# Kernel tuning notes

Measured on AMD Instinct MI355X. Metric: run time of the kernel, lower is better.

Reference implementation:

```python
import jax, jax.numpy as jnp
from jax import lax

D_MODEL = 1024
BATCH = 4
SEQ = 8192
DEPTH = 1

N_META = 16
HEAD_DIM = 64
SB_HEADS = D_MODEL // (2 * HEAD_DIM)
RW_HEADS = D_MODEL // (2 * HEAD_DIM)
SB_WIDTH = SB_HEADS * HEAD_DIM
RW_WIDTH = RW_HEADS * HEAD_DIM
DECAY_LORA = 64
AAA_LORA = 64
GATE_LORA = 128
RW_SHIFT_WIDTH = 3 * RW_WIDTH + DECAY_LORA + AAA_LORA + GATE_LORA
P_IN = 3 * SB_WIDTH + RW_SHIFT_WIDTH + 2 * D_MODEL
D_FF = -(-8 * D_MODEL // (3 * 256)) * 256
Q_BLOCK = 128
RMS_EPS = 1e-6
GN_EPS = 64e-5


def rms_norm(x, g):
    xf = x.astype(jnp.float32)
    y = xf * lax.rsqrt(jnp.mean(xf * xf, axis=-1, keepdims=True) + RMS_EPS)
    return (y * g.astype(jnp.float32)).astype(x.dtype)


def token_shift(p, mu):
    prev = jnp.pad(p, ((0, 0), (1, 0), (0, 0)))[:, :-1]
    return p + mu * (prev - p)


def sb_block(q_blk, q_pos, k, v):
    T = k.shape[2]
    z = jnp.einsum('bhqd,bhsd->bhqs', q_blk, k).astype(jnp.float32) * (HEAD_DIM ** -0.5)
    visible = jnp.arange(T)[None, :] < q_pos[:, None]
    neg_log_1m_beta = jnp.where(visible, jax.nn.softplus(z), 0.0)
    between = lax.cumsum(neg_log_1m_beta, axis=3, reverse=True) - neg_log_1m_beta
    weights = jnp.where(visible, jnp.exp(jax.nn.log_sigmoid(z) - between), 0.0)
    return jnp.einsum('bhqs,bhsd->bhqd', weights.astype(v.dtype), v)


def stick_breaking_attention(q, k, v):
    B, T, _ = q.shape
    S = T - N_META
    nb = S // Q_BLOCK
    to_heads = lambda t: t.reshape(B, T, SB_HEADS, HEAD_DIM).transpose(0, 2, 1, 3)
    q, k, v = to_heads(q), to_heads(k), to_heads(v)
    lead = sb_block(q[:, :, :N_META], jnp.arange(N_META), k, v)
    qb = q[:, :, N_META:].reshape(B, SB_HEADS, nb, Q_BLOCK, HEAD_DIM).transpose(2, 0, 1, 3, 4)
    starts = N_META + Q_BLOCK * jnp.arange(nb)
    body = lambda args: sb_block(args[0], args[1] + jnp.arange(Q_BLOCK), k, v)
    out = lax.map(body, (qb, starts))
    out = out.transpose(1, 2, 0, 3, 4).reshape(B, SB_HEADS, S, HEAD_DIM)
    o = jnp.concatenate([lead, out], axis=2)
    return o.transpose(0, 2, 1, 3).reshape(B, T, SB_WIDTH)


def rwkv7_scan(r, decay, k, v, kk, a):
    B, T, H, N = r.shape

    def step(S, inp):
        r_t, w_t, k_t, v_t, kk_t, a_t = inp
        sa = jnp.einsum('bhvk,bhk->bhv', S, -kk_t)
        S = (S * w_t[:, :, None, :] + sa[..., None] * (kk_t * a_t)[:, :, None, :]
             + v_t[..., None] * k_t[:, :, None, :])
        y = jnp.einsum('bhvk,bhk->bhv', S, r_t)
        return S, y

    xs = tuple(jnp.moveaxis(t, 1, 0) for t in (r, decay, k, v, kk, a))
    S0 = jnp.zeros((B, H, N, N), jnp.float32)
    _, ys = lax.scan(step, S0, xs)
    return jnp.moveaxis(ys, 0, 1)


def rwkv7_time_mix(r, k, v, xw, xa, xg, decay_up, decay_base, aaa_up, aaa_base, gate_up,
                   k_k, k_a, r_k, ln_gain, ln_bias):
    B, T, _ = r.shape
    f32 = jnp.float32
    heads = lambda t: t.astype(f32).reshape(B, T, RW_HEADS, HEAD_DIM)
    w_log = -jax.nn.softplus(-(decay_base + jnp.tanh(xw) @ decay_up)) - 0.5
    decay = jnp.exp(-jnp.exp(w_log.astype(f32)))
    a = jax.nn.sigmoid(aaa_base + xa @ aaa_up)
    g = jax.nn.sigmoid(xg) @ gate_up
    kk = heads(k * k_k)
    kk = kk / jnp.maximum(jnp.sqrt(jnp.sum(kk * kk, axis=-1, keepdims=True)), 1e-12)
    k = k * (1.0 + (a - 1.0) * k_a)
    rh, kh, vh, ah = heads(r), heads(k), heads(v), heads(a)
    y = rwkv7_scan(rh, heads(decay), kh, vh, kk, ah)
    mu = jnp.mean(y, axis=-1, keepdims=True)
    var = jnp.mean(jnp.square(y - mu), axis=-1, keepdims=True)
    y = ((y - mu) * lax.rsqrt(var + GN_EPS)).reshape(B, T, RW_WIDTH)
    y = y * ln_gain.astype(f32) + ln_bias.astype(f32)
    bonus = jnp.sum(rh * kh * r_k.astype(f32), axis=-1, keepdims=True) * vh
    y = (y + bonus.reshape(B, T, RW_WIDTH)) * g.astype(f32)
    return y.astype(r.dtype)


def setup_inputs(seed: int = 0) -> dict:
    key = jax.random.key(seed)
    ks = jax.random.split(key, 26)
    nrm = lambda k, shape, s: jax.random.normal(k, shape, jnp.float32) * s
    L = DEPTH
    return {
        'x': nrm(ks[0], (BATCH, SEQ, D_MODEL), 1.0),
        'meta_tokens': nrm(ks[1], (N_META, D_MODEL), 1.0),
        'norm_mix_pre': 1.0 + nrm(ks[2], (L, D_MODEL), 0.05),
        'norm_mix_post': 1.0 + nrm(ks[3], (L, D_MODEL), 0.05),
        'w_in': nrm(ks[4], (L, D_MODEL, P_IN), D_MODEL ** -0.5),
        'rw_shift_mu': jax.random.uniform(ks[5], (L, RW_SHIFT_WIDTH), jnp.float32),
        'rw_decay_up': nrm(ks[6], (L, DECAY_LORA, RW_WIDTH), 0.5 * DECAY_LORA ** -0.5),
        'rw_decay_base': jax.random.uniform(ks[7], (L, RW_WIDTH), jnp.float32, -6.0, -1.0),
        'rw_aaa_up': nrm(ks[8], (L, AAA_LORA, RW_WIDTH), AAA_LORA ** -0.5),
        'rw_aaa_base': nrm(ks[9], (L, RW_WIDTH), 0.1),
        'rw_gate_up': nrm(ks[10], (L, GATE_LORA, RW_WIDTH), GATE_LORA ** -0.5),
        'rw_k_k': 0.85 + nrm(ks[11], (L, RW_WIDTH), 0.1),
        'rw_k_a': 1.0 + nrm(ks[12], (L, RW_WIDTH), 0.1),
        'rw_r_k': nrm(ks[13], (L, RW_HEADS, HEAD_DIM), 0.1),
        'rw_ln_gain': 1.0 + nrm(ks[14], (L, RW_WIDTH), 0.05),
        'rw_ln_bias': nrm(ks[15], (L, RW_WIDTH), 0.02),
        'w_branch_sb': nrm(ks[16], (L, SB_WIDTH, D_MODEL), SB_WIDTH ** -0.5),
        'w_branch_rw': nrm(ks[17], (L, RW_WIDTH, D_MODEL), RW_WIDTH ** -0.5),
        'w_out': nrm(ks[18], (L, D_MODEL, D_MODEL), D_MODEL ** -0.5),
        'norm_ffn_pre': 1.0 + nrm(ks[19], (L, D_MODEL), 0.05),
        'norm_ffn_post': 1.0 + nrm(ks[20], (L, D_MODEL), 0.05),
        'w_ffn_gate': nrm(ks[21], (L, D_MODEL, D_FF), D_MODEL ** -0.5),
        'w_ffn_up': nrm(ks[22], (L, D_MODEL, D_FF), D_MODEL ** -0.5),
        'w_ffn_down': nrm(ks[23], (L, D_FF, D_MODEL), D_FF ** -0.5),
    }


def reference(x, meta_tokens, norm_mix_pre, norm_mix_post, w_in, rw_shift_mu, rw_decay_up,
              rw_decay_base, rw_aaa_up, rw_aaa_base, rw_gate_up, rw_k_k, rw_k_a, rw_r_k,
              rw_ln_gain, rw_ln_bias, w_branch_sb, w_branch_rw, w_out, norm_ffn_pre,
              norm_ffn_post, w_ffn_gate, w_ffn_up, w_ffn_down):
    B = x.shape[0]
    meta = jnp.broadcast_to(meta_tokens[None].astype(x.dtype), (B, N_META, D_MODEL))
    h = jnp.concatenate([meta, x], axis=1)
    cut = [3 * SB_WIDTH, 3 * SB_WIDTH + RW_SHIFT_WIDTH, 3 * SB_WIDTH + RW_SHIFT_WIDTH + D_MODEL]
    rw_cut = [RW_WIDTH, 2 * RW_WIDTH, 3 * RW_WIDTH, 3 * RW_WIDTH + DECAY_LORA,
              3 * RW_WIDTH + DECAY_LORA + AAA_LORA]
    for l in range(DEPTH):
        u = rms_norm(h, norm_mix_pre[l]) @ w_in[l]
        u_sb, u_rw, gate_sb, gate_rw = jnp.split(u, cut, axis=-1)
        sq, sk, sv = jnp.split(u_sb, 3, axis=-1)
        o_sb = stick_breaking_attention(sq, sk, sv)
        u_rw = token_shift(u_rw, rw_shift_mu[l])
        rr, rk, rv, rxw, rxa, rxg = jnp.split(u_rw, rw_cut, axis=-1)
        o_rw = rwkv7_time_mix(rr, rk, rv, rxw, rxa, rxg, rw_decay_up[l], rw_decay_base[l],
                              rw_aaa_up[l], rw_aaa_base[l], rw_gate_up[l], rw_k_k[l], rw_k_a[l],
                              rw_r_k[l], rw_ln_gain[l], rw_ln_bias[l])
        merged = (jax.nn.sigmoid(gate_sb) * (o_sb @ w_branch_sb[l])
                  + jax.nn.sigmoid(gate_rw) * (o_rw @ w_branch_rw[l]))
        h = h + rms_norm(merged @ w_out[l], norm_mix_post[l])
        f = rms_norm(h, norm_ffn_pre[l])
        f = (jax.nn.silu(f @ w_ffn_gate[l]) * (f @ w_ffn_up[l])) @ w_ffn_down[l]
        h = h + rms_norm(f, norm_ffn_post[l])
    return h[:, N_META:]
```

## Files before the change

### kernel.hip

```cpp
#include <hip/hip_runtime.h>
#include <hip/hip_cooperative_groups.h>
#include <cstdio>
#include <cstdint>
#include <type_traits>
namespace cg = cooperative_groups;

#ifndef MULTI_LAUNCH
#define MULTI_LAUNCH 0
#endif

typedef unsigned short bf16_t;
typedef short bf16x8 __attribute__((ext_vector_type(8)));
typedef float f32x4 __attribute__((ext_vector_type(4)));
typedef float f32x2 __attribute__((ext_vector_type(2)));
typedef unsigned u32x2 __attribute__((ext_vector_type(2)));
typedef unsigned u32x4 __attribute__((ext_vector_type(4)));
typedef _Float16 h16x2 __attribute__((ext_vector_type(2)));
typedef _Float16 h16x4 __attribute__((ext_vector_type(4)));
typedef _Float16 h16x8 __attribute__((ext_vector_type(8)));

constexpr int D = 1024, NB = 4, SEQ = 8192, NMETA = 16, T = SEQ + NMETA, TP = 8320, MP = NB * TP, MS = NB * SEQ;
constexpr int PIN = 5376, DFF = 2816, NH = 8, RWS = 1792;
constexpr float RMS_EPS = 1e-6f, GN_EPS = 64e-5f;

constexpr size_t WS_CTL = 0;
constexpr size_t WS_BAR = 4096;
constexpr size_t WS_CTL_BYTES = 32768;
constexpr size_t WS_WIN = WS_CTL_BYTES;
constexpr size_t WS_WSB = WS_WIN + (size_t)PIN * D * 2;
constexpr size_t WS_WRW = WS_WSB + (size_t)D * 512 * 2;
constexpr size_t WS_WOUT = WS_WRW + (size_t)D * 512 * 2;
constexpr size_t WS_WGU = WS_WOUT + (size_t)D * D * 2;
constexpr size_t WS_WD = WS_WGU + (size_t)2 * DFF * D * 2;
constexpr size_t WS_WL = WS_WD + (size_t)D * DFF * 2;
constexpr size_t R_QKV = WS_WL + (size_t)512 * 256 * 2;
constexpr size_t QKV_ONE = (size_t)MP * 512 * 2;
constexpr size_t R_URW = R_QKV + 3 * QKV_ONE;
constexpr size_t R_SI = R_URW + (size_t)MP * RWS * 2;
constexpr size_t SI_ONE = (size_t)MP * 512 * 2;
constexpr size_t R_G = R_SI + 6 * SI_ONE;
constexpr size_t WS_END = R_G + SI_ONE;
constexpr size_t O_A0 = R_SI;
constexpr size_t O_Y = R_URW;
constexpr size_t O_OSB = R_URW + (size_t)MP * 512 * 4;
constexpr size_t O_ORW = R_QKV;
constexpr size_t O_T1 = R_SI;
constexpr size_t O_M = R_SI + (size_t)MS * D * 4;
constexpr size_t O_P = R_QKV;
constexpr size_t O_F = R_SI;
constexpr size_t O_ACT = R_QKV;
constexpr size_t O_DN = R_SI + (size_t)MS * D * 2;
static_assert(O_OSB + (size_t)MS * 512 * 2 <= R_SI, "overlay");
static_assert(O_M + (size_t)MS * D * 2 <= WS_END, "overlay");
static_assert(O_ACT + (size_t)MS * DFF * 2 <= R_SI, "overlay");
static_assert(O_DN + (size_t)MS * D * 4 <= WS_END, "overlay");
static_assert(WS_END <= (size_t)512 * 1024 * 1024, "workspace");

constexpr int LDS_BYTES = 131072 + 64;

struct Params { const float* in[24]; float* out; unsigned char* ws; };

extern __shared__ __attribute__((aligned(16))) unsigned char smem[];

typedef __bf16 b16x2 __attribute__((ext_vector_type(2)));
__device__ __forceinline__ unsigned pk_bf16(float lo, float hi) { const f32x2 v = {lo, hi}; return __builtin_bit_cast(unsigned, __builtin_convertvector(v, b16x2)); }
__device__ __forceinline__ float bf2f(unsigned short v) { return __uint_as_float((unsigned)v << 16); }
__device__ __forceinline__ float sigmoidf_(float x) { return __builtin_amdgcn_rcpf(1.0f + __expf(-x)); }
__device__ __forceinline__ float softplusf_(float x) { return fmaxf(x, 0.f) + __logf(1.0f + __expf(-fabsf(x))); }
template <int CTRL> __device__ __forceinline__ float dppf(float x) { return __builtin_bit_cast(float, __builtin_amdgcn_mov_dpp(__builtin_bit_cast(int, x), CTRL, 0xf, 0xf, true)); }
__device__ __forceinline__ float reduce16(float v) {
    v += dppf<0xB1>(v); v += dppf<0x4E>(v); v += dppf<0x141>(v); v += dppf<0x140>(v); return v;
}
__device__ __forceinline__ float wave_sum(float v) {
#pragma unroll
    for (int o = 1; o < 64; o <<= 1) v += __shfl_xor(v, o);
    return v;
}

#define LAS __attribute__((address_space(3)))
#define XB_TMO      128
#define XB_XCNT(j)  (256  + 64 * (j))
#define XB_XSUB(j)  (1280 + 64 * (j))
#define XB_XGEN(j)  (2304 + 64 * (j))
#define XB_TOP      3328
#define XB_TOPGEN   3392
#define XCD_BAR_WORDS 3456
#define XB_SPIN_CAP (1u << 18)
__device__ __forceinline__ unsigned xb_ld(unsigned* p)              { return __hip_atomic_load(p, __ATOMIC_RELAXED, __HIP_MEMORY_SCOPE_AGENT); }
// ... 34 lines not shown
            __builtin_amdgcn_fence(__ATOMIC_RELEASE, "agent");
            asm volatile("s_waitcnt vmcnt(0)" ::: "memory");
            const unsigned og = xb_add(&bar[XB_TOP], 1u);
            const unsigned tg = og / nx;
            if (og + 1u == (tg + 1u) * nx) xb_add(&bar[XB_TOPGEN], 1u);
            else XB_SPIN(xb_ld(&bar[XB_TOPGEN]) == tg, bar);
            __builtin_amdgcn_fence(__ATOMIC_ACQUIRE, "agent");
            xb_add(&bar[XB_XGEN(b.x)], 1u);
            asm volatile("s_waitcnt vmcnt(0)" ::: "memory");
        } else {
            XB_SPIN(xb_ld(&bar[XB_XGEN(b.x)]) == gen, bar);
            __builtin_amdgcn_fence(__ATOMIC_ACQUIRE, "agent");
            asm volatile("s_waitcnt vmcnt(0)" ::: "memory");
        }
    }
    __syncthreads();
}

constexpr int BM = 256, BK = 64, HALF = 128, HTB = HALF * BK * 2, NXCD = 8, WGM = 8;
__device__ __forceinline__ int lds_byte(int r, int c) { const int st = (r >> 4) * 2 + (c >> 5), rr = r & 15, cc = c & 31, ob = rr * 64 + cc * 2; return st * 1024 + (ob ^ (((ob >> 9) & 1) << 5)); }
__device__ __forceinline__ void stage_rc(int b, int& R, int& C) { const int st = b / 1024, sb = b % 1024, swz = sb ^ (((sb >> 9) & 1) << 5); R = (st >> 1) * 16 + swz / 64; C = (st & 1) * 32 + (swz % 64) / 2; }
struct Unit { int pm, pn; };
struct Sched {
    int nM, nN, nwg, G, c;
    __device__ __forceinline__ bool next(int i, Unit& u) const {
        const long L = (long)i * G + c; if (L >= nwg) return false;
        int wgid = (int)L; { const int q = nwg / NXCD, r = nwg % NXCD, xcd = wgid % NXCD, off = wgid / NXCD; wgid = (xcd < r ? xcd * (q + 1) : r * (q + 1) + (xcd - r) * q) + off; }
        const int nig = WGM * nN, gid = wgid / nig, fm = gid * WGM, gsz = (nM - fm) < WGM ? (nM - fm) : WGM;
        u.pm = fm + ((wgid % nig) % gsz); u.pn = (wgid % nig) / gsz; return true;
    }
};

template <class Epi>
__device__ __forceinline__ void gemm_phase(const bf16_t* __restrict__ Ag, const bf16_t* __restrict__ Btg, const int K, const int nM, const int nN, const Epi& E) {
    LAS unsigned char* lds = (LAS unsigned char*)smem;
    const int tid = threadIdx.x, wid = __builtin_amdgcn_readfirstlane(tid >> 6), lane = tid & 63, wr = wid >> 2, wc = wid & 3, fr = lane & 15, fq = lane >> 4;
    const int nt = K / BK;
    Sched S; S.nM = nM; S.nN = nN; S.nwg = nM * nN; S.G = gridDim.x; S.c = blockIdx.x;
    unsigned voffA[2], voffB[2];
#pragma unroll
    for (int i = 0; i < 2; ++i) { int R, C; stage_rc(tid * 16 + i * 8192, R, C); voffA[i] = (unsigned)(R * K + C) * 2u; voffB[i] = voffA[i]; }
    const size_t kstep = (size_t)(BK * 2);
    const size_t hstep = (size_t)HALF * K * 2;
    const size_t tstep = 2 * hstep;
    const unsigned ldsw = (unsigned)wid * 1024u;
    const int aoff = lds_byte(wr * 64 + fr, fq * 8), boff = lds_byte(wc * 32 + fr, fq * 8);
#define PG8_SA(b, h) (((b) * 2 + (h)) * HTB)
#define PG8_SB(b, h) ((4 + (b) * 2 + (h)) * HTB)
#define PG8_STAGE(bufoff, gbase, voff) do { _Pragma("unroll") for (int _i = 0; _i < 2; ++_i) \
        __builtin_amdgcn_global_load_lds((const unsigned*)((const char*)(gbase) + (voff)[_i]), (LAS unsigned*)(lds + (bufoff) + ldsw + _i * 8192), 16, 0, 0); } while (0)
#define PG8_LDA(dst, b, h) do { _Pragma("unroll") for (int m = 0; m < 4; ++m) _Pragma("unroll") for (int k = 0; k < 2; ++k) dst[m][k] = *(const LAS bf16x8*)(lds + PG8_SA(b, h) + aoff + m * 2048 + k * 1024); } while (0)
#define PG8_LDB(dst, b, h) do { _Pragma("unroll") for (int n = 0; n < 2; ++n) _Pragma("unroll") for (int k = 0; k < 2; ++k) dst[n][k] = *(const LAS bf16x8*)(lds + PG8_SB(b, h) + boff + n * 2048 + k * 1024); } while (0)
#define PG8_MMA(ai, bj, At, Bt) do { __builtin_amdgcn_s_setprio(1); _Pragma("unroll") for (int m = 0; m < 4; ++m) _Pragma("unroll") for (int n = 0; n < 2; ++n) _Pragma("unroll") for (int k = 0; k < 2; ++k) \
        acc[ai][bj][m][n] = __builtin_amdgcn_mfma_f32_16x16x32_bf16(Bt[n][k], At[m][k], acc[ai][bj][m][n], 0, 0, 0); __builtin_amdgcn_s_setprio(0); } while (0)
#define PG8_WAIT_V(n) asm volatile("s_waitcnt vmcnt(" #n ")" ::: "memory")
#define PG8_WAIT_L(n) asm volatile("s_waitcnt lgkmcnt(" #n ")" ::: "memory")
#define PG8_BAR __builtin_amdgcn_s_barrier()
#define PG8_SCHED __builtin_amdgcn_sched_barrier(0)
    Unit cur, nxt; int ui = 0;
    __syncthreads();
    if (!S.next(0, cur)) return;
    f32x4 acc[2][2][4][2];
#pragma unroll
    for (int a = 0; a < 2; ++a)
#pragma unroll
        for (int b = 0; b < 2; ++b)
#pragma unroll
            for (int m = 0; m < 4; ++m)
#pragma unroll
                for (int n = 0; n < 2; ++n) acc[a][b][m][n] = (f32x4){0.f, 0.f, 0.f, 0.f};
    bf16x8 At[4][2], B0[2][2], B1[2][2];
    const char* cA = (const char*)Ag + (size_t)cur.pm * tstep; const char* cB = (const char*)Btg + (size_t)cur.pn * tstep;
    PG8_STAGE(PG8_SB(0, 0), cB, voffB); PG8_STAGE(PG8_SA(0, 0), cA, voffA); PG8_STAGE(PG8_SB(0, 1), cB + hstep, voffB); PG8_STAGE(PG8_SA(0, 1), cA + hstep, voffA);
    if (wr == 1) PG8_BAR;
    PG8_WAIT_V(4); PG8_BAR;
    PG8_STAGE(PG8_SB(1, 0), cB + kstep, voffB); PG8_STAGE(PG8_SA(1, 0), cA + kstep, voffA); PG8_STAGE(PG8_SB(1, 1), cB + hstep + kstep, voffB);
    PG8_WAIT_V(6); PG8_BAR;
    for (;;) {
        const bool has_next = S.next(ui + 1, nxt);
        const char* nA = has_next ? (const char*)Ag + (size_t)nxt.pm * tstep : cA; const char* nB = has_next ? (const char*)Btg + (size_t)nxt.pn * tstep : cB;
        for (int t = 0; t < nt; t += 2) {
            const bool last = (t == nt - 2);
            const char* a1 = cA + (size_t)(t + 1) * kstep;
            const char* a2 = last ? nA : cA + (size_t)(t + 2) * kstep; const char* b2 = last ? nB : cB + (size_t)(t + 2) * kstep;
            const char* a3 = a2 + kstep; const char* b3 = b2 + kstep;
            PG8_LDB(B0, 0, 0); PG8_SCHED; PG8_LDA(At, 0, 0); PG8_STAGE(PG8_SA(1, 1), a1 + hstep, voffA);
            PG8_WAIT_L(8); PG8_BAR; PG8_WAIT_L(0); PG8_MMA(0, 0, At, B0); PG8_BAR; PG8_SCHED;
            PG8_LDB(B1, 0, 1); PG8_STAGE(PG8_SB(0, 0), b2, voffB);
            PG8_BAR; PG8_WAIT_L(0); PG8_MMA(0, 1, At, B1); PG8_BAR;
            PG8_LDA(At, 0, 1); PG8_STAGE(PG8_SA(0, 0), a2, voffA);
            PG8_BAR; PG8_WAIT_L(0); PG8_MMA(1, 0, At, B0); PG8_BAR; PG8_SCHED;
            PG8_STAGE(PG8_SB(0, 1), b2 + hstep, voffB);
            PG8_WAIT_V(6); PG8_BAR; PG8_MMA(1, 1, At, B1); PG8_BAR;
            PG8_LDB(B0, 1, 0); PG8_SCHED; PG8_LDA(At, 1, 0); PG8_STAGE(PG8_SA(0, 1), a2 + hstep, voffA);
            PG8_WAIT_L(8); PG8_BAR; PG8_WAIT_L(0); PG8_MMA(0, 0, At, B0); PG8_BAR; PG8_SCHED;
            PG8_LDB(B1, 1, 1); PG8_STAGE(PG8_SB(1, 0), b3, voffB);
            PG8_BAR; PG8_WAIT_L(0); PG8_MMA(0, 1, At, B1); PG8_BAR;
            PG8_LDA(At, 1, 1); PG8_STAGE(PG8_SA(1, 0), a3, voffA);
            PG8_BAR; PG8_WAIT_L(0); PG8_MMA(1, 0, At, B0); PG8_BAR; PG8_SCHED;
            PG8_STAGE(PG8_SB(1, 1), b3 + hstep, voffB);
            PG8_WAIT_V(6); PG8_BAR; PG8_MMA(1, 1, At, B1); PG8_BAR;
        }
        {
            const int brow = cur.pm * BM, bcol = cur.pn * BM;
#pragma unroll
            for (int ai = 0; ai < 2; ++ai)
#pragma unroll
                for (int m = 0; m < 4; ++m) {
#pragma unroll
                    for (int bj = 0; bj < 2; ++bj)
                        E(brow + ai * HALF + wr * 64 + m * 16 + fr, bcol + bj * HALF + wc * 32, fq, acc[ai][bj][m][0], acc[ai][bj][m][1]);
                    asm volatile("" ::: "memory");
// ... 138 lines not shown
            const int lane = threadIdx.x & 63, row0 = it * 32 + (threadIdx.x >> 6) * 4;
            f32x4 v[4][4];
#pragma unroll
            for (int r = 0; r < 4; ++r) {
                const int row = row0 + r, b = row / TP, t = row - b * TP;
                const float* src = t < NMETA ? p.in[1] + (size_t)t * D : p.in[0] + ((size_t)b * SEQ + (t < T ? t - NMETA : 0)) * D;
#pragma unroll
                for (int j = 0; j < 4; ++j) v[r][j] = *(const f32x4*)(src + 4 * lane + 256 * j);
            }
            f32x4 g[4];
#pragma unroll
            for (int j = 0; j < 4; ++j) g[j] = *(const f32x4*)(p.in[2] + 4 * lane + 256 * j);
#pragma unroll
            for (int r = 0; r < 4; ++r) {
                const int row = row0 + r, b = row / TP, t = row - b * TP;
                float ss = 0.f;
#pragma unroll
                for (int j = 0; j < 4; ++j) ss += (v[r][j][0] * v[r][j][0] + v[r][j][1] * v[r][j][1]) + (v[r][j][2] * v[r][j][2] + v[r][j][3] * v[r][j][3]);
                const float rs = t < T ? rsqrtf(wave_sum(ss) * (1.0f / D) + RMS_EPS) : 0.f;
                bf16_t* orow = (bf16_t*)(ws + O_A0) + (size_t)row * D;
#pragma unroll
                for (int j = 0; j < 4; ++j) {
                    u32x2 w; w.x = pk_bf16(v[r][j][0] * rs * g[j][0], v[r][j][1] * rs * g[j][1]); w.y = pk_bf16(v[r][j][2] * rs * g[j][2], v[r][j][3] * rs * g[j][3]);
                    *(u32x2*)(orow + 4 * lane + 256 * j) = w;
                }
            }
        }
    }
}

__device__ __forceinline__ void phase1(const Params& p) {
    unsigned char* ws = p.ws;
    EpiInProj epi{(bf16_t*)(ws + R_QKV), (_Float16*)(ws + R_URW), (bf16_t*)p.out};
    gemm_phase((const bf16_t*)(ws + O_A0), (const bf16_t*)(ws + WS_WIN), D, MP / BM, PIN / BM, epi);
}

constexpr int SI_R = 0, SI_W = 1, SI_K = 2, SI_V = 3, SI_KK = 4, SI_B = 5;
constexpr int ALD = 264;
constexpr int P2_WLS = 64 * ALD * 2;
constexpr int P2_MU = P2_WLS;
constexpr int P2_AL = P2_MU + 1024;
__device__ __forceinline__ void phase2_main(const Params& p) {
    unsigned char* ws = p.ws;
    const int tid = threadIdx.x, wave = tid >> 6, lane = tid & 63, fr = lane & 15, fq = lane >> 4;
    const int h = blockIdx.x & 7, nslot = (gridDim.x >> 3) * 8, slot = (blockIdx.x >> 3) * 8 + wave;
    const _Float16* urw = (const _Float16*)(ws + R_URW);
    const float* mu = p.in[5];
    bf16_t* WLs = (bf16_t*)smem;
    float* mus = (float*)(smem + P2_MU);
    bf16_t* Al = (bf16_t*)(smem + P2_AL) + wave * (16 * ALD);
    __syncthreads();
    {
        const bf16_t* WL = (const bf16_t*)(ws + WS_WL) + (size_t)h * 64 * 256;
#pragma unroll
        for (int i = 0; i < 4; ++i) { const int idx = tid + 512 * i, row = idx >> 5, c16 = idx & 31; *(u32x4*)(WLs + row * ALD + c16 * 8) = *(const u32x4*)(WL + row * 256 + c16 * 8); }
        if (tid < 256) mus[tid] = mu[1536 + tid];
    }
    __syncthreads();
    if (blockIdx.x >= nslot) return;
    _Float16* SI = (_Float16*)(ws + R_SI);
    bf16_t* G = (bf16_t*)(ws + R_G);
    constexpr size_t SIE = (size_t)MP * 512;
#pragma unroll 1
    for (int g = slot; g < NB * 514; g += nslot) {
        const int ub = g / 514, ui = g - ub * 514, row0 = ub * TP + ui * 16;
        {
            const int half = lane >> 5, pc = (lane & 31) * 8;
// ... 124 lines not shown
        __builtin_amdgcn_wave_barrier();
    }
}
__device__ __forceinline__ void phase2_kmax(const Params& p, int item) {
    unsigned char* ws = p.ws;
    const int bh = item >> 2, qr = item & 3, tid = threadIdx.x;
    float* red = (float*)(smem + P2_AL + 8 * 16 * ALD * 2);
    float ss = 0.f;
    for (int t = qr * 2052 + tid; t < (qr + 1) * 2052; t += 512) {
        const bf16_t* kr = (const bf16_t*)(ws + R_QKV) + QKV_ONE / 2 + ((size_t)bh * TP + t) * 64;
        float s1 = 0.f;
#pragma unroll
        for (int q = 0; q < 8; ++q) {
            const u32x4 v = *(const u32x4*)(kr + q * 8);
#pragma unroll
            for (int e = 0; e < 4; ++e) { const float lo = __uint_as_float(v[e] << 16), hi = __uint_as_float(v[e] & 0xffff0000u); s1 += lo * lo + hi * hi; }
        }
        ss = fmaxf(ss, s1);
    }
#pragma unroll
    for (int o = 1; o < 64; o <<= 1) ss = fmaxf(ss, __shfl_xor(ss, o));
    __syncthreads();
    if ((tid & 63) == 0) red[tid >> 6] = ss;
    __syncthreads();
    if (tid == 0) {
        float m = red[0];
#pragma unroll
        for (int w = 1; w < 8; ++w) m = fmaxf(m, red[w]);
        ((float*)(ws + WS_CTL))[16 + item] = m;
    }
}
__device__ __forceinline__ void phase2(const Params& p) {
    phase2_main(p);
    for (int it = (int)gridDim.x - 1 - (int)blockIdx.x; it < 128; it += gridDim.x) phase2_kmax(p, it);
}

constexpr int SC_TC = 32, SC_NC = (T + SC_TC - 1) / SC_TC;
constexpr int SC_ARR = SC_TC * 64;
constexpr int SC_VOFF = 5 * SC_ARR, SC_COFF = SC_VOFF + SC_TC * 16;
constexpr int SC_BUF = (SC_COFF + SC_TC) * 4;
constexpr int SC_YOFF = 2 * SC_BUF, SC_YBUF = SC_TC * 16 * 4;
__device__ __forceinline__ float dot4(const f32x4& a, const f32x4& b) {
    f32x2 t = __builtin_shufflevector(a, a, 0, 1) * __builtin_shufflevector(b, b, 0, 1);
    t = __builtin_shufflevector(a, a, 2, 3) * __builtin_shufflevector(b, b, 2, 3) + t;
    return t[0] + t[1];
}
__device__ __forceinline__ void reduce16x2(float& a, float& b) {
    a += dppf<0xB1>(a); b += dppf<0xB1>(b); a += dppf<0x4E>(a); b += dppf<0x4E>(b);
    a += dppf<0x141>(a); b += dppf<0x141>(b); a += dppf<0x140>(a); b += dppf<0x140>(b);
}
__device__ __forceinline__ void scan_unit(const Params& p, int unit) {
    unsigned char* ws = p.ws;
    const int bh = unit >> 2, vr0 = (unit & 3) * 16, tid = threadIdx.x, wave = tid >> 6, lane = tid & 63;
    const _Float16* SI = (const _Float16*)(ws + R_SI);
    constexpr size_t SIE = (size_t)MP * 512;
    float* Y = (float*)(ws + O_Y);
    const size_t hb = (size_t)bh * TP * 64;
    __syncthreads();
    if (wave >= 4) {
        const int i = tid - 256, ip = i >= 8 ? i - 8 : i;
        const int arrs[5] = {SI_R, SI_W, SI_K, SI_KK, SI_B};
        u32x4 rg[5], rp[3]; unsigned rv;
        auto issue = [&](int c) {
            const size_t off = hb + (size_t)c * SC_TC * 64;
#pragma unroll
            for (int a = 0; a < 5; ++a) rg[a] = *(const u32x4*)(SI + arrs[a] * SIE + off + i * 8);
            rp[0] = *(const u32x4*)(SI + SI_W * SIE + off + ip * 8);
            rp[1] = *(const u32x4*)(SI + SI_K * SIE + off + ip * 8);
            rp[2] = *(const u32x4*)(SI + SI_B * SIE + off + ip * 8);
            rv = *(const unsigned*)(SI + SI_V * SIE + off + (i >> 3) * 64 + vr0 + (i & 7) * 2);
        };
        auto commit = [&](int bufi) {
            float* buf = (float*)(smem + bufi * SC_BUF);
            float f[5][8];
#pragma unroll
            for (int a = 0; a < 5; ++a) {
                const h16x8 hv = __builtin_bit_cast(h16x8, rg[a]);
#pragma unroll
                for (int e = 0; e < 8; ++e) f[a][e] = (float)hv[e];
            }
            const bool odd = (i >> 3) & 1;
            float ckk = 0.f, cbk = 0.f;
            {
                const h16x8 pw = __builtin_bit_cast(h16x8, rp[0]), pk = __builtin_bit_cast(h16x8, rp[1]), pb = __builtin_bit_cast(h16x8, rp[2]);
#pragma unroll
                for (int e = 0; e < 8; ++e) {
                    const float kk2 = f[3][e];
                    ckk += (float)pk[e] * kk2; cbk += (float)pb[e] * kk2;
                    if (odd) f[3][e] = (1.0f - (float)pw[e]) * kk2;
                }
            }
            ckk += dppf<0xB1>(ckk); cbk += dppf<0xB1>(cbk); ckk += dppf<0x4E>(ckk); cbk += dppf<0x4E>(cbk); ckk += dppf<0x141>(ckk); cbk += dppf<0x141>(cbk);
#pragma unroll
            for (int a = 0; a < 5; ++a) {
                f32x4 lo, hi;
#pragma unroll
                for (int e = 0; e < 4; ++e) { lo[e] = f[a][e]; hi[e] = f[a][4 + e]; }
                if (a == 1) { lo = 1.0f - lo; hi = 1.0f - hi; }
                if (a == 4) { lo = -lo; hi = -hi; }
                *(f32x4*)(buf + a * SC_ARR + i * 8) = lo; *(f32x4*)(buf + a * SC_ARR + i * 8 + 4) = hi;
            }
            const h16x2 v2 = __builtin_bit_cast(h16x2, rv);
            f32x2 vf; vf[0] = (float)v2[0]; vf[1] = (float)v2[1];
            *(f32x2*)(buf + SC_VOFF + (i >> 3) * 16 + (i & 7) * 2) = vf;
            if (odd && (i & 7) == 0) { f32x2 cf; cf[0] = ckk; cf[1] = cbk; *(f32x2*)(buf + SC_COFF + (i >> 4) * 2) = cf; }
        };
        auto yout = [&](int c) {
            const float* yb = (const float*)(smem + SC_YOFF + (c & 1) * SC_YBUF);
            const f32x2 v = *(const f32x2*)(yb + (i >> 3) * 16 + (i & 7) * 2);
            *(f32x2*)(Y + hb + (size_t)(c * SC_TC + (i >> 3)) * 64 + vr0 + (i & 7) * 2) = v;
        };
        issue(0); commit(0); issue(1);
        __syncthreads();
        for (int c = 0; c < SC_NC; ++c) {
            if (c > 0) yout(c - 1);
            if (c + 1 < SC_NC) commit((c + 1) & 1);
            if (c + 2 < SC_NC) issue(c + 2);
            __syncthreads();
        }
        yout(SC_NC - 1);
    } else {
        const int rl = wave * 4 + (lane >> 4), sub = lane & 15;
        const bool odd_lane = lane & 1; const int yoff = (lane & 1) * 16 + rl;
        f32x4 S = {0.f, 0.f, 0.f, 0.f};
        __syncthreads();
        for (int c = 0; c < SC_NC; ++c) {
            const float* buf = (const float*)(smem + (c & 1) * SC_BUF);
            float* yb = (float*)(smem + SC_YOFF + (c & 1) * SC_YBUF);
            const float* bp = buf + sub * 4;
#define SC_LD(arr, s) (*(const f32x4*)(bp + (arr) * SC_ARR + (s) * 64))
            f32x4 r1 = SC_LD(0, 0), w1 = SC_LD(1, 0), k1 = SC_LD(2, 0), q1 = SC_LD(3, 0), n1 = SC_LD(4, 0);
            f32x4 r2 = SC_LD(0, 1), w2 = SC_LD(1, 1), k2 = SC_LD(2, 1), g2 = SC_LD(3, 1), n2 = SC_LD(4, 1);
            float v1 = buf[SC_VOFF + rl], v2 = buf[SC_VOFF + 16 + rl];
            f32x2 cf = *(const f32x2*)(buf + SC_COFF);
#pragma unroll
            for (int pr = 0; pr < SC_TC / 2; ++pr) {
                const int sn = 2 * pr + 2;
                const f32x4 r1n = SC_LD(0, sn), w1n = SC_LD(1, sn), k1n = SC_LD(2, sn), q1n = SC_LD(3, sn), n1n = SC_LD(4, sn);
                const f32x4 r2n = SC_LD(0, sn + 1), w2n = SC_LD(1, sn + 1), k2n = SC_LD(2, sn + 1), g2n = SC_LD(3, sn + 1), n2n = SC_LD(4, sn + 1);
                const float v1n = buf[SC_VOFF + sn * 16 + rl], v2n = buf[SC_VOFF + (sn + 1) * 16 + rl];
                const f32x2 cfn = *(const f32x2*)(buf + SC_COFF + (pr + 1) * 2);
                __builtin_amdgcn_sched_barrier(0x7);
                float d1 = dot4(S, q1), e2 = dot4(S, g2);
// ... 91 lines not shown
                const int s = kb * 64 + n * 16 + fq * 4 + j;
                const float C = Arow + nsuf[n] + ex[n] + sp[n][j];
                wgt[n][j] = s < tq ? __expf(z[n][j] - C) : 0.f;
            }
        Arow += nsuf[0] + sg[0];
#pragma unroll
        for (int ks = 0; ks < 2; ++ks) {
            u32x4 pw; pw.x = pk_bf16(wgt[2 * ks][0], wgt[2 * ks][1]); pw.y = pk_bf16(wgt[2 * ks][2], wgt[2 * ks][3]);
            pw.z = pk_bf16(wgt[2 * ks + 1][0], wgt[2 * ks + 1][1]); pw.w = pk_bf16(wgt[2 * ks + 1][2], wgt[2 * ks + 1][3]);
            const bf16x8 pf = __builtin_bit_cast(bf16x8, pw);
#pragma unroll
            for (int nd = 0; nd < 4; ++nd) {
                u32x4 vw;
                const u32x2 v0 = *(const u32x2*)(Vt + (nd * 16 + fr) * KLD + (2 * ks) * 16 + fq * 4);
                const u32x2 v1 = *(const u32x2*)(Vt + (nd * 16 + fr) * KLD + (2 * ks + 1) * 16 + fq * 4);
                vw.x = v0.x; vw.y = v0.y; vw.z = v1.x; vw.w = v1.y;
                O[nd] = __builtin_amdgcn_mfma_f32_16x16x32_bf16(pf, __builtin_bit_cast(bf16x8, vw), O[nd], 0, 0, 0);
            }
        }
    }
    __syncthreads();
    bf16_t* osb = (bf16_t*)(ws + O_OSB);
#pragma unroll
    for (int j = 0; j < 4; ++j) {
        const int t = t0 + wave * 16 + fq * 4 + j;
        if (t >= NMETA && t < T) {
#pragma unroll
            for (int nd = 0; nd < 4; ++nd) osb[(size_t)(b * SEQ + t - NMETA) * 512 + h * 64 + nd * 16 + fr] = (bf16_t)(pk_bf16(O[nd][j], 0.f) & 0xffffu);
        }
    }
}

constexpr int N_SCAN = 128, N_ATTN = 32 * 65;
__device__ __forceinline__ void phase3(const Params& p, int cw = 0, int first = 0, int last = N_SCAN + N_ATTN) {
    unsigned* ctr = (unsigned*)(p.ws + WS_CTL) + cw;
    volatile int* slot = (volatile int*)(smem + 131072 - 16);
    for (;;) {
        __syncthreads();
        if (threadIdx.x == 0) *slot = (int)atomicAdd(ctr, 1u);
        __syncthreads();
        const int u = *slot + first;
        if (u >= last) break;
        if (u < N_SCAN) scan_unit(p, u); else attn_unit(p, u - N_SCAN);
    }
}

__device__ __forceinline__ void phase3c(const Params& p) {
    unsigned char* ws = p.ws;
    const _Float16* SI = (const _Float16*)(ws + R_SI);
    constexpr size_t SIE = (size_t)MP * 512;
    const float* Y = (const float*)(ws + O_Y);
    const bf16_t* G = (const bf16_t*)(ws + R_G);
    bf16_t* orw = (bf16_t*)(ws + O_ORW);
    const int tid = threadIdx.x, sub = tid & 15;
    constexpr int U = 4;
    for (int it = blockIdx.x; it < 32 * 64; it += gridDim.x) {
        const int bh = it >> 6, c4 = it & 63, b = bh >> 3, h = bh & 7;
        const int c = h * 64 + sub * 4;
        const f32x4 gain = *(const f32x4*)(p.in[14] + c), bias = *(const f32x4*)(p.in[15] + c), rk = *(const f32x4*)(p.in[13] + c);
        f32x4 y[U]; h16x4 r4[U], k4[U], v4[U]; u32x2 g2[U];
#pragma unroll
        for (int u = 0; u < U; ++u) {
            const int t = NMETA + (c4 * U + u) * 32 + (tid >> 4);
            const size_t base = ((size_t)bh * TP + t) * 64 + sub * 4;
            const size_t pbase = ((size_t)bh * TP + t) * 64 + (sub & 3) * 16 + (sub >> 2) * 4;
            y[u] = *(const f32x4*)(Y + base);
            r4[u] = *(const h16x4*)(SI + SI_R * SIE + pbase); k4[u] = *(const h16x4*)(SI + SI_K * SIE + pbase); v4[u] = *(const h16x4*)(SI + SI_V * SIE + base);
            g2[u] = *(const u32x2*)(G + pbase);
        }
#pragma unroll
        for (int u = 0; u < U; ++u) {
            const int t = NMETA + (c4 * U + u) * 32 + (tid >> 4);
            const float mean = reduce16((y[u][0] + y[u][1]) + (y[u][2] + y[u][3])) * (1.0f / 64.0f);
            const f32x4 dy = y[u] - mean;
            const float var = reduce16((dy[0] * dy[0] + dy[1] * dy[1]) + (dy[2] * dy[2] + dy[3] * dy[3])) * (1.0f / 64.0f);
            const float rs = rsqrtf(var + GN_EPS);
            float bs = 0.f;
#pragma unroll
            for (int j = 0; j < 4; ++j) bs += (float)r4[u][j] * (float)k4[u][j] * rk[j];
            bs = reduce16(bs);
            const float gg[4] = {__uint_as_float(g2[u].x << 16), __uint_as_float(g2[u].x & 0xffff0000u), __uint_as_float(g2[u].y << 16), __uint_as_float(g2[u].y & 0xffff0000u)};
            float o[4];
#pragma unroll
            for (int j = 0; j < 4; ++j) o[j] = (dy[j] * rs * gain[j] + bias[j] + bs * (float)v4[u][j]) * gg[j];
            u32x2 w; w.x = pk_bf16(o[0], o[1]); w.y = pk_bf16(o[2], o[3]);
            *(u32x2*)(orw + (size_t)(b * SEQ + t - NMETA) * 512 + c) = w;
        }
    }
}

__device__ __forceinline__ void phase4(const Params& p) {
    unsigned char* ws = p.ws;
    EpiBranch1 e1{(float*)(ws + O_T1), (const bf16_t*)p.out};
    EpiBranch2 e2{(const float*)(ws + O_T1), (const bf16_t*)p.out, (bf16_t*)(ws + O_M)};
    gemm_phase((const bf16_t*)(ws + O_OSB), (const bf16_t*)(ws + WS_WSB), 512, MS / BM, D / BM, e1);
    gemm_phase((const bf16_t*)(ws + O_ORW), (const bf16_t*)(ws + WS_WRW), 512, MS / BM, D / BM, e2);
}
__device__ __forceinline__ void phase5(const Params& p) {
    unsigned char* ws = p.ws;
    EpiF32 e{(float*)(ws + O_P)};
    gemm_phase((const bf16_t*)(ws + O_M), (const bf16_t*)(ws + WS_WOUT), D, MS / BM, D / BM, e);
}
__device__ __forceinline__ void phase6(const Params& p) {
    unsigned char* ws = p.ws;
    const int lane = threadIdx.x & 63;
// ... 90 lines not shown
}

#if MULTI_LAUNCH
template <int PH> __global__ void __launch_bounds__(512) fwd_phase(Params p) { run_phase(p, PH); }
#else
__global__ void __launch_bounds__(512) fwd_mega(Params p) {
    cg::grid_group grid = cg::this_grid();
    volatile LAS unsigned* st = (volatile LAS unsigned*)(smem + 131072);
    if (threadIdx.x == 0) { st[0] = 0u; st[1] = 0u; }
    __syncthreads();
    const XcdBarrier xb = xcd_barrier_post((unsigned*)(p.ws + WS_BAR), st);
    if (p.out == nullptr) grid.sync();
    phase0(p); xcd_barrier(xb); phase1(p); xcd_barrier(xb); phase2(p); xcd_barrier(xb); phase3(p); xcd_barrier(xb); phase3c(p); xcd_barrier(xb);
    phase4(p); xcd_barrier(xb); phase5(p); xcd_barrier(xb); phase6(p); xcd_barrier(xb); phase7(p); xcd_barrier(xb); phase8(p); xcd_barrier(xb); phase9(p);
}
#endif

extern "C" void kernel_launch(void* const* d_in, const int* in_sizes, int n_in, void* d_out, int out_size, void* d_ws, size_t ws_size, hipStream_t stream) {
    static int grid = 0;
    if (grid == 0) {
        if (n_in != 24 || out_size != MS * D || ws_size < WS_END) { fprintf(stderr, "kernel_launch: unexpected shapes (n_in %d out %d ws %zu need %zu)\n", n_in, out_size, ws_size, (size_t)WS_END); grid = -1; return; }
        int dev = 0, cus = 0, per_cu = 0;
        (void)hipGetDevice(&dev);
        (void)hipDeviceGetAttribute(&cus, hipDeviceAttributeMultiprocessorCount, dev);
#if MULTI_LAUNCH
        per_cu = 1;
#else
        (void)hipFuncSetAttribute((const void*)fwd_mega, hipFuncAttributeMaxDynamicSharedMemorySize, LDS_BYTES);
        (void)hipOccupancyMaxActiveBlocksPerMultiprocessor(&per_cu, (const void*)fwd_mega, 512, LDS_BYTES);
        if (per_cu < 1) { fprintf(stderr, "kernel_launch: occupancy query says %d blocks per CU\n", per_cu); per_cu = 1; }
        if (per_cu > 1) per_cu = 1;
#endif
        grid = cus * per_cu;
    }
    if (grid < 0) return;
    Params p{};
    for (int i = 0; i < 24; ++i) p.in[i] = (const float*)d_in[i];
    p.out = (float*)d_out; p.ws = (unsigned char*)d_ws;
#if MULTI_LAUNCH
#define LP(PH) do { (void)hipFuncSetAttribute((const void*)fwd_phase<PH>, hipFuncAttributeMaxDynamicSharedMemorySize, LDS_BYTES); hipLaunchKernelGGL(fwd_phase<PH>, dim3(grid), dim3(512), LDS_BYTES, stream, p); } while (0)
    LP(0); LP(1); LP(2); LP(3); LP(4); LP(5); LP(6); LP(7); LP(8); LP(9); LP(10);
#undef LP
#else
    if (hipMemsetAsync(d_ws, 0, WS_CTL_BYTES, stream) != hipSuccess) { fprintf(stderr, "kernel_launch: hipMemsetAsync of the control words failed\n"); return; }
    void* args[] = {&p};
    hipError_t e = hipLaunchCooperativeKernel((const void*)fwd_mega, dim3(grid), dim3(512), args, LDS_BYTES, stream);
    if (e != hipSuccess) fprintf(stderr, "cooperative launch failed: %s (grid %d)\n", hipGetErrorString(e), grid);
#endif
}
```

Before: 2.213 ms.

## Overlap RWKV scan with remaining input-projection GEMM and kmax work

Splits the input projection GEMM so phase1 computes only the RWKV-related N tiles. The stick-breaking q/k/v tiles and the kmax prep then run on the workgroups not busy with the 128 scan units in phase3. Those workgroups synchronize among themselves with a sub-barrier before the attention work queue starts. The workspace layout is rearranged so these buffers can coexist, and the scan output Y is stored as bf16 instead of fp32 to cut traffic. This risks load imbalance between the scan and GEMM groups, and the bf16 Y loses precision before the group norm.

```diff
diff --git a/kernel.hip b/kernel.hip
--- a/kernel.hip
+++ b/kernel.hip
@@ -33,27 +33,30 @@
 constexpr size_t WS_WGU = WS_WOUT + (size_t)D * D * 2;
 constexpr size_t WS_WD = WS_WGU + (size_t)2 * DFF * D * 2;
 constexpr size_t WS_WL = WS_WD + (size_t)D * DFF * 2;
-constexpr size_t R_QKV = WS_WL + (size_t)512 * 256 * 2;
+constexpr size_t R_A0 = WS_WL + (size_t)512 * 256 * 2;
+constexpr size_t R_URW = R_A0 + (size_t)MP * D * 2;
+constexpr size_t R_QKV = R_URW;
 constexpr size_t QKV_ONE = (size_t)MP * 512 * 2;
-constexpr size_t R_URW = R_QKV + 3 * QKV_ONE;
 constexpr size_t R_SI = R_URW + (size_t)MP * RWS * 2;
 constexpr size_t SI_ONE = (size_t)MP * 512 * 2;
 constexpr size_t R_G = R_SI + 6 * SI_ONE;
-constexpr size_t WS_END = R_G + SI_ONE;
-constexpr size_t O_A0 = R_SI;
-constexpr size_t O_Y = R_URW;
-constexpr size_t O_OSB = R_URW + (size_t)MP * 512 * 4;
-constexpr size_t O_ORW = R_QKV;
+constexpr size_t R_TAIL = R_G + SI_ONE;
+constexpr size_t O_Y = R_TAIL;
+constexpr size_t O_OSB = R_TAIL + SI_ONE;
+constexpr size_t WS_END = O_OSB + (size_t)MS * 512 * 2;
+constexpr size_t O_A0 = R_A0;
+constexpr size_t O_ORW = R_A0;
 constexpr size_t O_T1 = R_SI;
 constexpr size_t O_M = R_SI + (size_t)MS * D * 4;
-constexpr size_t O_P = R_QKV;
+constexpr size_t O_P = R_A0;
 constexpr size_t O_F = R_SI;
-constexpr size_t O_ACT = R_QKV;
+constexpr size_t O_ACT = R_A0;
 constexpr size_t O_DN = R_SI + (size_t)MS * D * 2;
-static_assert(O_OSB + (size_t)MS * 512 * 2 <= R_SI, "overlay");
-static_assert(O_M + (size_t)MS * D * 2 <= WS_END, "overlay");
+static_assert(3 * QKV_ONE <= (size_t)MP * RWS * 2, "overlay");
+static_assert(O_M + (size_t)MS * D * 2 <= R_TAIL, "overlay");
 static_assert(O_ACT + (size_t)MS * DFF * 2 <= R_SI, "overlay");
-static_assert(O_DN + (size_t)MS * D * 4 <= WS_END, "overlay");
+static_assert(O_P + (size_t)MS * D * 4 <= R_SI, "overlay");
+static_assert(O_DN + (size_t)MS * D * 4 <= R_TAIL, "overlay");
 static_assert(WS_END <= (size_t)512 * 1024 * 1024, "workspace");
 
 constexpr int LDS_BYTES = 131072 + 64;
@@ -154,11 +157,12 @@
 };
 
 template <class Epi>
-__device__ __forceinline__ void gemm_phase(const bf16_t* __restrict__ Ag, const bf16_t* __restrict__ Btg, const int K, const int nM, const int nN, const Epi& E) {
+__device__ __forceinline__ void gemm_phase(const bf16_t* __restrict__ Ag, const bf16_t* __restrict__ Btg, const int K, const int nM, const int nN, const Epi& E,
+                                           const int G = (int)gridDim.x, const int c = (int)blockIdx.x, const int pn_from = 1 << 30, const int pn_add = 0) {
     LAS unsigned char* lds = (LAS unsigned char*)smem;
     const int tid = threadIdx.x, wid = __builtin_amdgcn_readfirstlane(tid >> 6), lane = tid & 63, wr = wid >> 2, wc = wid & 3, fr = lane & 15, fq = lane >> 4;
     const int nt = K / BK;
-    Sched S; S.nM = nM; S.nN = nN; S.nwg = nM * nN; S.G = gridDim.x; S.c = blockIdx.x;
+    Sched S; S.nM = nM; S.nN = nN; S.nwg = nM * nN; S.G = G; S.c = c;
     unsigned voffA[2], voffB[2];
 #pragma unroll
     for (int i = 0; i < 2; ++i) { int R, C; stage_rc(tid * 16 + i * 8192, R, C); voffA[i] = (unsigned)(R * K + C) * 2u; voffB[i] = voffA[i]; }
@@ -182,6 +186,7 @@
     Unit cur, nxt; int ui = 0;
     __syncthreads();
     if (!S.next(0, cur)) return;
+    if (cur.pn >= pn_from) cur.pn += pn_add;
     f32x4 acc[2][2][4][2];
 #pragma unroll
     for (int a = 0; a < 2; ++a)
@@ -200,6 +205,7 @@
     PG8_WAIT_V(6); PG8_BAR;
     for (;;) {
         const bool has_next = S.next(ui + 1, nxt);
+        if (has_next && nxt.pn >= pn_from) nxt.pn += pn_add;
         const char* nA = has_next ? (const char*)Ag + (size_t)nxt.pm * tstep : cA; const char* nB = has_next ? (const char*)Btg + (size_t)nxt.pn * tstep : cB;
         for (int t = 0; t < nt; t += 2) {
             const bool last = (t == nt - 2);
@@ -404,7 +410,7 @@
 __device__ __forceinline__ void phase1(const Params& p) {
     unsigned char* ws = p.ws;
     EpiInProj epi{(bf16_t*)(ws + R_QKV), (_Float16*)(ws + R_URW), (bf16_t*)p.out};
-    gemm_phase((const bf16_t*)(ws + O_A0), (const bf16_t*)(ws + WS_WIN), D, MP / BM, PIN / BM, epi);
+    gemm_phase((const bf16_t*)(ws + O_A0), (const bf16_t*)(ws + WS_WIN), D, MP / BM, 7, epi, (int)gridDim.x, (int)blockIdx.x, 0, 6);
 }
 
 constexpr int SI_R = 0, SI_W = 1, SI_K = 2, SI_V = 3, SI_KK = 4, SI_B = 5;
@@ -595,7 +601,6 @@
 }
 __device__ __forceinline__ void phase2(const Params& p) {
     phase2_main(p);
-    for (int it = (int)gridDim.x - 1 - (int)blockIdx.x; it < 128; it += gridDim.x) phase2_kmax(p, it);
 }
 
 constexpr int SC_TC = 32, SC_NC = (T + SC_TC - 1) / SC_TC;
@@ -617,7 +622,7 @@
     const int bh = unit >> 2, vr0 = (unit & 3) * 16, tid = threadIdx.x, wave = tid >> 6, lane = tid & 63;
     const _Float16* SI = (const _Float16*)(ws + R_SI);
     constexpr size_t SIE = (size_t)MP * 512;
-    float* Y = (float*)(ws + O_Y);
+    bf16_t* Y = (bf16_t*)(ws + O_Y);
     const size_t hb = (size_t)bh * TP * 64;
     __syncthreads();
     if (wave >= 4) {
@@ -671,7 +676,7 @@
         auto yout = [&](int c) {
             const float* yb = (const float*)(smem + SC_YOFF + (c & 1) * SC_YBUF);
             const f32x2 v = *(const f32x2*)(yb + (i >> 3) * 16 + (i & 7) * 2);
-            *(f32x2*)(Y + hb + (size_t)(c * SC_TC + (i >> 3)) * 64 + vr0 + (i & 7) * 2) = v;
+            *(unsigned*)(Y + hb + (size_t)(c * SC_TC + (i >> 3)) * 64 + vr0 + (i & 7) * 2) = pk_bf16(v[0], v[1]);
         };
         issue(0); commit(0); issue(1);
         __syncthreads();
@@ -829,16 +834,40 @@
 }
 
 constexpr int N_SCAN = 128, N_ATTN = 32 * 65;
-__device__ __forceinline__ void phase3(const Params& p, int cw = 0, int first = 0, int last = N_SCAN + N_ATTN) {
-    unsigned* ctr = (unsigned*)(p.ws + WS_CTL) + cw;
+__device__ __forceinline__ void sub_barrier(unsigned* ctr, unsigned target, bool arrive) {
+    asm volatile("s_waitcnt vmcnt(0)" ::: "memory");
+    __syncthreads();
+    if (threadIdx.x == 0) {
+        if (arrive) { __builtin_amdgcn_fence(__ATOMIC_RELEASE, "agent"); asm volatile("s_waitcnt vmcnt(0)" ::: "memory"); (void)xb_add(ctr, 1u); }
+        unsigned sp = 0u;
+        while (xb_ld(ctr) < target) { __builtin_amdgcn_s_sleep(2); if (++sp > (1u << 22)) break; }
+        __builtin_amdgcn_fence(__ATOMIC_ACQUIRE, "agent");
+        asm volatile("s_waitcnt vmcnt(0)" ::: "memory");
+    }
+    __syncthreads();
+}
+__device__ __forceinline__ void phase3(const Params& p) {
+    unsigned char* ws = p.ws;
+    unsigned* ctl = (unsigned*)(ws + WS_CTL);
+    const int nother = (int)gridDim.x - N_SCAN;
+    if ((int)blockIdx.x < N_SCAN) {
+        scan_unit(p, blockIdx.x);
+    } else {
+        EpiInProj epi{(bf16_t*)(ws + R_QKV), (_Float16*)(ws + R_URW), (bf16_t*)p.out};
+        gemm_phase((const bf16_t*)(ws + O_A0), (const bf16_t*)(ws + WS_WIN), D, MP / BM, 14, epi, nother, (int)blockIdx.x - N_SCAN, 6, 7);
+        sub_barrier(ctl + 256, (unsigned)nother, true);
+        for (int it = (int)blockIdx.x - N_SCAN; it < 128; it += nother) phase2_kmax(p, it);
+        sub_barrier(ctl + 320, (unsigned)nother, true);
+    }
+    sub_barrier(ctl + 320, (unsigned)nother, false);
     volatile int* slot = (volatile int*)(smem + 131072 - 16);
     for (;;) {
         __syncthreads();
-        if (threadIdx.x == 0) *slot = (int)atomicAdd(ctr, 1u);
+        if (threadIdx.x == 0) *slot = (int)atomicAdd(ctl, 1u);
         __syncthreads();
-        const int u = *slot + first;
-        if (u >= last) break;
-        if (u < N_SCAN) scan_unit(p, u); else attn_unit(p, u - N_SCAN);
+        const int u = *slot;
+        if (u >= N_ATTN) break;
+        attn_unit(p, u);
     }
 }
 
@@ -846,7 +875,7 @@
     unsigned char* ws = p.ws;
     const _Float16* SI = (const _Float16*)(ws + R_SI);
     constexpr size_t SIE = (size_t)MP * 512;
-    const float* Y = (const float*)(ws + O_Y);
+    const bf16_t* Y = (const bf16_t*)(ws + O_Y);
     const bf16_t* G = (const bf16_t*)(ws + R_G);
     bf16_t* orw = (bf16_t*)(ws + O_ORW);
     const int tid = threadIdx.x, sub = tid & 15;
@@ -855,19 +884,20 @@
         const int bh = it >> 6, c4 = it & 63, b = bh >> 3, h = bh & 7;
         const int c = h * 64 + sub * 4;
         const f32x4 gain = *(const f32x4*)(p.in[14] + c), bias = *(const f32x4*)(p.in[15] + c), rk = *(const f32x4*)(p.in[13] + c);
-        f32x4 y[U]; h16x4 r4[U], k4[U], v4[U]; u32x2 g2[U];
+        u32x2 yb2[U]; f32x4 y[U]; h16x4 r4[U], k4[U], v4[U]; u32x2 g2[U];
 #pragma unroll
         for (int u = 0; u < U; ++u) {
             const int t = NMETA + (c4 * U + u) * 32 + (tid >> 4);
             const size_t base = ((size_t)bh * TP + t) * 64 + sub * 4;
             const size_t pbase = ((size_t)bh * TP + t) * 64 + (sub & 3) * 16 + (sub >> 2) * 4;
-            y[u] = *(const f32x4*)(Y + base);
+            yb2[u] = *(const u32x2*)(Y + base);
             r4[u] = *(const h16x4*)(SI + SI_R * SIE + pbase); k4[u] = *(const h16x4*)(SI + SI_K * SIE + pbase); v4[u] = *(const h16x4*)(SI + SI_V * SIE + base);
             g2[u] = *(const u32x2*)(G + pbase);
         }
 #pragma unroll
         for (int u = 0; u < U; ++u) {
             const int t = NMETA + (c4 * U + u) * 32 + (tid >> 4);
+            y[u][0] = __uint_as_float(yb2[u].x << 16); y[u][1] = __uint_as_float(yb2[u].x & 0xffff0000u); y[u][2] = __uint_as_float(yb2[u].y << 16); y[u][3] = __uint_as_float(yb2[u].y & 0xffff0000u);
             const float mean = reduce16((y[u][0] + y[u][1]) + (y[u][2] + y[u][3])) * (1.0f / 64.0f);
             const f32x4 dy = y[u] - mean;
             const float var = reduce16((dy[0] * dy[0] + dy[1] * dy[1]) + (dy[2] * dy[2] + dy[3] * dy[3])) * (1.0f / 64.0f);
@@ -1024,6 +1054,7 @@
         if (per_cu > 1) per_cu = 1;
 #endif
         grid = cus * per_cu;
+        if (grid <= N_SCAN) { fprintf(stderr, "kernel_launch: grid %d too small (needs more than %d workgroups)\n", grid, N_SCAN); grid = -1; return; }
     }
     if (grid < 0) return;
     Params p{};
```

Result: faster. 2.075 ms (-6.2%).
